# Performance work log

Measured on AMD Instinct MI355X. Metric: run time of the kernel, lower is better.

## Reference

```python
import jax
import jax.numpy as jnp
from jax import lax

D_MODEL = 1024
BATCH = 8
SEQ = 4096
DEPTH = 4

GRID_W = 64
CTX_LEN = 256
N_MIXERS = 2
EXPAND = 2
D_INNER = EXPAND * D_MODEL
RW_HEAD = 64
RW_HEADS = D_INNER // RW_HEAD
R_DECAY = 64
R_AAA = 64
R_MV = 32
HG_DK = 128
HG_HEADS = D_INNER // HG_DK
HG_DV = D_INNER // HG_HEADS
CHUNK = 64
N_RW = (DEPTH + 1) // 2
N_HG = DEPTH // 2
NORM_EPS = 1e-6
LN_X_EPS = 64e-5


def _rmsnorm(x, g):
    xf = x.astype(jnp.float32)
    y = xf * lax.rsqrt(jnp.mean(xf * xf, axis=-1, keepdims=True) + NORM_EPS)
    return (y * g.astype(jnp.float32)).astype(x.dtype)


def _heads(t, n_heads):
    return t.reshape(t.shape[0], t.shape[1], n_heads, t.shape[2] // n_heads)


def _qshift_grid(h, rows):
    b, s, d = h.shape
    q = d // 4
    g = jnp.pad(h.reshape(b, rows, GRID_W, d), ((0, 0), (1, 1), (1, 1), (0, 0)))
    left = g[:, 1:-1, :-2, :q]
    right = g[:, 1:-1, 2:, q:2 * q]
    up = g[:, :-2, 1:-1, 2 * q:3 * q]
    down = g[:, 2:, 1:-1, 3 * q:]
    return jnp.concatenate([left, right, up, down], axis=-1).reshape(b, s, d)


def _shift_seq(h):
    half = h.shape[-1] // 2
    prev = jnp.pad(h[:, :-1, :half], ((0, 0), (1, 0), (0, 0)))
    nxt = jnp.pad(h[:, 1:, half:], ((0, 0), (0, 1), (0, 0)))
    return jnp.concatenate([prev, nxt], axis=-1)


def _rwkv7_features(h, hs, mix, proj, w0, w1, w2, a0, a1, a2, k_k, k_a, v_res, v_first):
    f32 = jnp.float32
    xx = hs - h
    xr, xw, xk, xv, xa, xg = [h + xx * mix[n] for n in range(6)]
    r = xr @ proj[0]
    k = xk @ proj[1]
    v = xv @ proj[2]
    z = jax.nn.silu(xg @ proj[3])
    v_raw = v
    if v_res is not None:
        v0, v1, v2 = v_res
        v = v + (v_first - v) * jax.nn.sigmoid(v0 + (xv @ v1) @ v2)
    kk = _heads(k * k_k, RW_HEADS).astype(f32)
    kk = kk * lax.rsqrt(jnp.maximum(jnp.sum(kk * kk, axis=-1, keepdims=True), 1e-24))
    dirs = []
    for d in range(2):
        u = (w0[d] + jnp.tanh(xw @ w1[d]) @ w2[d]).astype(f32)
        log_w = -jnp.exp(-jax.nn.softplus(-u) - 0.5)
        a = jax.nn.sigmoid((a0[d] + (xa @ a1[d]) @ a2[d]).astype(f32))
        k_d = k.astype(f32) * (1.0 + (a - 1.0) * k_a.astype(f32))
        dirs.append((_heads(log_w, RW_HEADS), _heads(a, RW_HEADS), _heads(k_d, RW_HEADS)))
    return (_heads(r, RW_HEADS).astype(f32), _heads(v, RW_HEADS).astype(f32), z, kk, dirs, v_raw)


def _rwkv7_scan(r, log_w, k, v, kk, a, s0, reverse, emit):
    def step(s, xs):
        w_t, k_t, v_t, kk_t, a_t = xs[:5]
        sa = jnp.einsum('bhvk,bhk->bhv', s, -kk_t)
        s = (s * jnp.exp(w_t)[:, :, None, :] + sa[..., None] * (kk_t * a_t)[:, :, None, :]
             + v_t[..., None] * k_t[:, :, None, :])
        y = jnp.einsum('bhvk,bhk->bhv', s, xs[5]) if emit else None
        return s, y
    xs = (log_w, k, v, kk, a) + ((r,) if emit else ())
    s_last, ys = lax.scan(step, s0, tuple(jnp.moveaxis(t, 1, 0) for t in xs), reverse=reverse)
    return (jnp.moveaxis(ys, 0, 1) if emit else None), s_last


def _rwkv7_out(ys, feats, r_k, ln_w, ln_b, w_o):
    r, v, z, _, dirs, _ = feats
    y = ys[0] + ys[1]
    mu = jnp.mean(y, axis=-1, keepdims=True)
    var = jnp.mean(jnp.square(y - mu), axis=-1, keepdims=True)
    y = (y - mu) * lax.rsqrt(var + LN_X_EPS)
    rk = r_k.astype(jnp.float32).reshape(RW_HEADS, RW_HEAD)
    bonus = sum(jnp.sum(r * kd * rk, axis=-1, keepdims=True) for (_, _, kd) in dirs) * v
    b, t = y.shape[:2]
    y = (y.reshape(b, t, D_INNER) * ln_w.astype(jnp.float32) + ln_b.astype(jnp.float32)
         + bonus.reshape(b, t, D_INNER))
    return (y.astype(z.dtype) * z) @ w_o


def _rwkv7_mixer(h_lat, h_ctx, rows, p, v_res, vf_lat, vf_ctx, ctx_out):
    mix, proj, w_o, w0, w1, w2, a0, a1, a2, k_k, k_a, r_k, ln_w, ln_b = p
    shared = (mix, proj, w0, w1, w2, a0, a1, a2, k_k, k_a, v_res)
    f_ctx = _rwkv7_features(h_ctx, _shift_seq(h_ctx), *shared, vf_ctx)
    f_lat = _rwkv7_features(h_lat, _qshift_grid(h_lat, rows), *shared, vf_lat)
    s0 = jnp.zeros((h_lat.shape[0], RW_HEADS, RW_HEAD, RW_HEAD), jnp.float32)

    def run(f, s_init, emit):
        r, v, _, kk, dirs, _ = f
        outs = [_rwkv7_scan(r, lw, kd, v, kk, a, s_init[d], d == 1, emit)
                for d, (lw, a, kd) in enumerate(dirs)]
        return [o[0] for o in outs], [o[1] for o in outs]

    ys_ctx, s_ctx = run(f_ctx, (s0, s0), ctx_out)
    ys_lat, _ = run(f_lat, s_ctx, True)
    y_lat = _rwkv7_out(ys_lat, f_lat, r_k, ln_w, ln_b, w_o)
    y_ctx = _rwkv7_out(ys_ctx, f_ctx, r_k, ln_w, ln_b, w_o) if ctx_out else None
    return y_lat, y_ctx, f_lat[5], f_ctx[5]


def _hgrn2_features(h, w_in, lb):
    f32 = jnp.float32
    q, f_fwd, f_bwd, i, g = jnp.split(h @ w_in, 5, axis=-1)
    lb = lb.astype(f32)
    dirs = []
    for fl in (f_fwd, f_bwd):
        f = lb + (1.0 - lb) * jax.nn.sigmoid(fl.astype(f32))
        dirs.append((_heads(1.0 - f, HG_HEADS), _heads(jnp.log(f), HG_HEADS)))
    return (_heads(jax.nn.silu(q), HG_HEADS).astype(f32), _heads(i, HG_HEADS).astype(f32), g, dirs)


def _to_chunks(t):
    b, s, h, d = t.shape
    return t.reshape(b, s // CHUNK, CHUNK, h, d).transpose(1, 0, 3, 2, 4)


def _hgrn2_chunk_scan(q, k, v, log_f, s0):
    mask = jnp.tril(jnp.ones((CHUNK, CHUNK), dtype=bool))[:, :, None]

    def step(s, xs):
        q_c, k_c, v_c, lf_c = xs
        cum = jnp.cumsum(lf_c, axis=2)
        diff = jnp.where(mask, cum[:, :, :, None, :] - cum[:, :, None, :, :], -jnp.inf)
        att = jnp.einsum('bhtk,bhsk,bhtsk->bhts', q_c, k_c, jnp.exp(diff))
        y = (jnp.einsum('bhts,bhsv->bhtv', att, v_c)
             + jnp.einsum('bhtk,bhkv->bhtv', q_c * jnp.exp(cum), s))
        last = cum[:, :, -1:, :]
        s = (jnp.exp(last[:, :, 0, :])[..., None] * s
             + jnp.einsum('bhsk,bhsv->bhkv', k_c * jnp.exp(last - cum), v_c))
        return s, y

    s_last, ys = lax.scan(step, s0, tuple(_to_chunks(t) for t in (q, k, v, log_f)))
    nc, b, h, c, d = ys.shape
    return ys.transpose(1, 0, 3, 2, 4).reshape(b, nc * c, h, d), s_last


def _hgrn2_final_state(k, v, log_f):
    cum = jnp.cumsum(log_f, axis=1)
    return jnp.einsum('bthk,bthv->bhkv', k * jnp.exp(cum[:, -1:] - cum), v)


def _hgrn2_out(y, g, gn, w_o):
    y = y * lax.rsqrt(jnp.mean(y * y, axis=-1, keepdims=True) + NORM_EPS) * gn.astype(jnp.float32)
    b, t = y.shape[:2]
    return (y.reshape(b, t, D_INNER).astype(g.dtype) * jax.nn.silu(g)) @ w_o


def _hgrn2_mixer(h_lat, h_ctx, w_in, w_o, gn, lb, ctx_out):
    rev = lambda t: t[:, ::-1]
    q_c, i_c, g_c, dirs_c = _hgrn2_features(h_ctx, w_in, lb)
    q_l, i_l, g_l, dirs_l = _hgrn2_features(h_lat, w_in, lb)
    (k_cf, lf_cf), (k_cb, lf_cb) = dirs_c
    (k_lf, lf_lf), (k_lb, lf_lb) = dirs_l
    if ctx_out:
        s0 = jnp.zeros((h_ctx.shape[0], HG_HEADS, HG_DK, HG_DV), jnp.float32)
        yc_f, s_f = _hgrn2_chunk_scan(q_c, k_cf, i_c, lf_cf, s0)
        yc_b, s_b = _hgrn2_chunk_scan(rev(q_c), rev(k_cb), rev(i_c), rev(lf_cb), s0)
        y_ctx = _hgrn2_out(yc_f + rev(yc_b), g_c, gn, w_o)
    else:
        s_f = _hgrn2_final_state(k_cf, i_c, lf_cf)
        s_b = _hgrn2_final_state(rev(k_cb), rev(i_c), rev(lf_cb))
        y_ctx = None
    yl_f, _ = _hgrn2_chunk_scan(q_l, k_lf, i_l, lf_lf, s_f)
    yl_b, _ = _hgrn2_chunk_scan(rev(q_l), rev(k_lb), rev(i_l), rev(lf_lb), s_b)
    y_lat = _hgrn2_out(yl_f + rev(yl_b), g_l, gn, w_o)
    return y_lat, y_ctx


def setup_inputs(seed: int = 0) -> dict:
    key = jax.random.key(seed)
    ks = iter(jax.random.split(key, 40))
    nrm = lambda shape, scale: scale * jax.random.normal(next(ks), shape, jnp.float32)
    D, DI = D_MODEL, D_INNER
    ramp = (jnp.arange(DI, dtype=jnp.float32) / (DI - 1)) ** 0.9
    return {
        "x": nrm((BATCH, SEQ, D), 1.0),
        "c": nrm((BATCH, D), 1.0),
        "ctx": nrm((BATCH, CTX_LEN, D), 1.0),
        "c_ctx": nrm((D,), 1.0),
        "mod_w": nrm((DEPTH, D, 3 * D), D ** -0.5),
        "mod_b": nrm((DEPTH, 3 * D), 0.01),
        "pre_g": 1.0 + nrm((DEPTH, D), 0.05),
        "post_g": 1.0 + nrm((DEPTH, D), 0.05),
        "rw_mix": jax.random.uniform(next(ks), (N_RW, 6, D), jnp.float32),
        "rw_proj": nrm((N_RW, 4, D, DI), D ** -0.5),
        "rw_wo": nrm((N_RW, DI, D), DI ** -0.5),
        "rw_w0": -6.0 + 5.0 * ramp + nrm((N_RW, 2, DI), 0.1),
        "rw_w1": nrm((N_RW, 2, D, R_DECAY), D ** -0.5),
        "rw_w2": nrm((N_RW, 2, R_DECAY, DI), 0.5 * R_DECAY ** -0.5),
        "rw_a0": nrm((N_RW, 2, DI), 0.1),
        "rw_a1": nrm((N_RW, 2, D, R_AAA), D ** -0.5),
        "rw_a2": nrm((N_RW, 2, R_AAA, DI), R_AAA ** -0.5),
        "rw_v0": nrm((N_RW - 1, DI), 0.1),
        "rw_v1": nrm((N_RW - 1, D, R_MV), D ** -0.5),
        "rw_v2": nrm((N_RW - 1, R_MV, DI), R_MV ** -0.5),
        "rw_kk": 0.85 + nrm((N_RW, DI), 0.05),
        "rw_ka": 1.0 + nrm((N_RW, DI), 0.05),
        "rw_rk": nrm((N_RW, DI), 0.1),
        "rw_lnw": 1.0 + nrm((N_RW, DI), 0.05),
        "rw_lnb": nrm((N_RW, DI), 0.01),
        "hg_win": nrm((N_HG, D, 5 * DI), D ** -0.5),
        "hg_wo": nrm((N_HG, DI, D), DI ** -0.5),
        "hg_gn": 1.0 + nrm((N_HG, HG_DV), 0.05),
        "hg_lb": nrm((DEPTH, DI), 0.1),
    }


def reference(x, c, ctx, c_ctx, mod_w, mod_b, pre_g, post_g, rw_mix, rw_proj, rw_wo, rw_w0, rw_w1,
              rw_w2, rw_a0, rw_a1, rw_a2, rw_v0, rw_v1, rw_v2, rw_kk, rw_ka, rw_rk, rw_lnw, rw_lnb,
              hg_win, hg_wo, hg_gn, hg_lb):
    rows = x.shape[1] // GRID_W
    sc = jax.nn.silu(c)
    scc = jax.nn.silu(c_ctx)
    p_lb = jax.nn.softmax(hg_lb.astype(jnp.float32), axis=0)
    lb_all = jnp.cumsum(p_lb, axis=0) - p_lb[0]
    vf_lat = None
    vf_ctx = None
    for i in range(DEPTH):
        ctx_out = i < DEPTH - 1
        shift, scale, gate = jnp.split(sc @ mod_w[i] + mod_b[i], 3, axis=-1)
        shift_c, scale_c, gate_c = jnp.split(scc @ mod_w[i] + mod_b[i], 3, axis=-1)
        h_lat = _rmsnorm(x, pre_g[i]) * (1.0 + scale[:, None]) + shift[:, None]
        h_ctx = _rmsnorm(ctx, pre_g[i]) * (1.0 + scale_c) + shift_c
        j = i // N_MIXERS
        if i % N_MIXERS == 0:
            p = (rw_mix[j], rw_proj[j], rw_wo[j], rw_w0[j], rw_w1[j], rw_w2[j], rw_a0[j], rw_a1[j],
                 rw_a2[j], rw_kk[j], rw_ka[j], rw_rk[j], rw_lnw[j], rw_lnb[j])
            v_res = None if j == 0 else (rw_v0[j - 1], rw_v1[j - 1], rw_v2[j - 1])
# ... rest of the reference not shown
```

## Files before the change

kernel.hip:

```cpp
#include <hip/hip_runtime.h>
#include <hip/hip_cooperative_groups.h>
#include <cstdio>
#include <cstdint>
namespace cg = cooperative_groups;

typedef unsigned short bf16_t;
using bf16x8 = __attribute__((ext_vector_type(8))) short;
using f32x16 = __attribute__((ext_vector_type(16))) float;
using f32x4 = __attribute__((ext_vector_type(4))) float;
using f2_t = __attribute__((ext_vector_type(2))) float;

constexpr int NB = 8, SEQ = 4096, CTX = 256, TT = 4352, DM = 1024, DI = 2048;
constexpr int GB = 4, NG = NB / GB, NTG = GB * TT;
constexpr int MT = NTG / 128;
constexpr float EPS = 1e-6f;

constexpr size_t OFF_PROJ = 0;
constexpr size_t OFF_RWO = OFF_PROJ + (size_t)2 * 4 * DI * DM;
constexpr size_t OFF_W1 = OFF_RWO + (size_t)2 * DM * DI;
constexpr size_t OFF_A1 = OFF_W1 + (size_t)2 * 128 * DM;
constexpr size_t OFF_V1 = OFF_A1 + (size_t)2 * 128 * DM;
constexpr size_t OFF_V2 = OFF_V1 + (size_t)32 * DM;
constexpr size_t OFF_HWIN = OFF_V2 + (size_t)DI * 32;
constexpr size_t OFF_HWO = OFF_HWIN + (size_t)2 * 5 * DI * DM;
constexpr size_t OFF_W2 = OFF_HWO + (size_t)2 * DM * DI;
constexpr size_t OFF_A2 = OFF_W2 + (size_t)4 * DI * 64;
constexpr size_t WT_TOTAL = OFF_A2 + (size_t)4 * DI * 64;
__device__ bf16_t g_wt[WT_TOTAL];

struct Params {
  const float *x, *c, *ctx, *c_ctx, *mod_w, *mod_b, *pre_g, *post_g, *rw_mix, *rw_proj, *rw_wo, *rw_w0, *rw_w1,
      *rw_w2, *rw_a0, *rw_a1, *rw_a2, *rw_v0, *rw_v1, *rw_v2, *rw_kk, *rw_ka, *rw_rk, *rw_lnw, *rw_lnb, *hg_win,
      *hg_wo, *hg_gn, *hg_lb;
  float* out;
  bf16_t *R, *K, *V, *Z, *WF, *YF, *YB, *VF, *H, *HR, *HR0, *LRW, *LRA, *LRV;
  float *O, *BN, *CTXB, *MODV, *LB;
};

typedef __bf16 hwbf2_t __attribute__((ext_vector_type(2)));
typedef float hwf2_t __attribute__((ext_vector_type(2)));
__device__ __forceinline__ unsigned pack2(float a, float b) {
  hwf2_t f = {a, b};
  hwbf2_t h = __builtin_convertvector(f, hwbf2_t);
  return __builtin_bit_cast(unsigned, h);
}
__device__ __forceinline__ bf16_t f2bf(float f) { return (bf16_t)(pack2(f, f) & 0xffffu); }
__device__ __forceinline__ float bf2f(bf16_t h) { return __uint_as_float(((unsigned)h) << 16); }
__device__ __forceinline__ float lo2f(unsigned u) { return __uint_as_float(u << 16); }
__device__ __forceinline__ float hi2f(unsigned u) { return __uint_as_float(u & 0xffff0000u); }
__device__ __forceinline__ float sigmoidf_(float x) { return 1.f / (1.f + __expf(-x)); }
__device__ __forceinline__ float siluf_(float x) { return x / (1.f + __expf(-x)); }

__device__ __forceinline__ void lds_barrier() { asm volatile("s_waitcnt lgkmcnt(0)\n\ts_barrier" ::: "memory"); }

__device__ __forceinline__ int opaque_tid() { int t = threadIdx.x; asm volatile("" : "+v"(t)); return t; }

template <int CTRL>
__device__ __forceinline__ float dppf(float v) {
  return __int_as_float(__builtin_amdgcn_update_dpp(0, __float_as_int(v), CTRL, 0xf, 0xf, true));
}
__device__ __forceinline__ float red4(float v) { v += dppf<0xB1>(v); v += dppf<0x4E>(v); return v; }
__device__ __forceinline__ float red8(float v) { v = red4(v); v += dppf<0x141>(v); return v; }
__device__ __forceinline__ float red16(float v) { v = red8(v); v += dppf<0x140>(v); return v; }
__device__ __forceinline__ float red64(float v) {
  v = red16(v);
  v += __shfl_xor(v, 16);
  v += __shfl_xor(v, 32);
  return v;
}

__device__ __forceinline__ void unpack8(const uint4& u, float* f) {
  f[0] = lo2f(u.x); f[1] = hi2f(u.x); f[2] = lo2f(u.y); f[3] = hi2f(u.y);
  f[4] = lo2f(u.z); f[5] = hi2f(u.z); f[6] = lo2f(u.w); f[7] = hi2f(u.w);
}
__device__ __forceinline__ uint4 pack8(const float* f) {
  uint4 u; u.x = pack2(f[0], f[1]); u.y = pack2(f[2], f[3]); u.z = pack2(f[4], f[5]); u.w = pack2(f[6], f[7]);
  return u;
}

__device__ __forceinline__ const float* row_in(const Params& p, int b, int t) {
  return t < CTX ? p.ctx + ((size_t)b * CTX + t) * DM : p.x + ((size_t)b * SEQ + (t - CTX)) * DM;
}
__device__ __forceinline__ float* row_cur(const Params& p, int b, int t) {
  return t < CTX ? p.CTXB + ((size_t)b * CTX + t) * DM : p.out + ((size_t)b * SEQ + (t - CTX)) * DM;
}

__device__ __forceinline__ void phase_mod(const Params& p, char* smem) {
  float* red = (float*)smem;
  const int tid = opaque_tid(), cl = tid & 63, kp = tid >> 6;
  for (int task = blockIdx.x; task < 4 * 48; task += gridDim.x) {
    const int l = task / 48, col = (task % 48) * 64 + cl;
    float acc[9];
#pragma unroll
    for (int r = 0; r < 9; ++r) acc[r] = 0.f;
    const float* W = p.mod_w + (size_t)l * DM * 3 * DM + col;
    for (int k = kp * 256; k < kp * 256 + 256; ++k) {
      const float w = W[(size_t)k * 3 * DM];
#pragma unroll
      for (int r = 0; r < 9; ++r) {
        const float cv = r < 8 ? p.c[r * DM + k] : p.c_ctx[k];
        acc[r] += siluf_(cv) * w;
      }
    }
    __syncthreads();
#pragma unroll
    for (int r = 0; r < 9; ++r) red[(kp * 9 + r) * 64 + cl] = acc[r];
    __syncthreads();
    for (int idx = tid; idx < 9 * 64; idx += 256) {
      const int r = idx >> 6, c2 = idx & 63;
      float s = 0.f;
      for (int q = 0; q < 4; ++q) s += red[(q * 9 + r) * 64 + c2];
      const int cc = (task % 48) * 64 + c2;
      p.MODV[((size_t)l * 9 + r) * 3 * DM + cc] = s + p.mod_b[l * 3 * DM + cc];
    }
  }
  for (int cidx = blockIdx.x * 256 + tid; cidx < DI; cidx += gridDim.x * 256) {
    float v[4], m = -1e30f;
    for (int l = 0; l < 4; ++l) { v[l] = p.hg_lb[l * DI + cidx]; m = fmaxf(m, v[l]); }
    float s = 0.f;
    for (int l = 0; l < 4; ++l) { v[l] = __expf(v[l] - m); s += v[l]; }
    float cum = 0.f;
    for (int l = 0; l < 4; ++l) { cum += v[l] / s; p.LB[l * DI + cidx] = cum - v[0] / s; }
  }
}

__device__ __forceinline__ void conv_matrix(const float* __restrict__ src, int K, int N, bf16_t* __restrict__ dst, char* smem) {
  float* ts = (float*)smem;
  const int tid = opaque_tid();
  const int ntn = N / 32, ntile = (K / 64) * ntn;
  for (int tile = blockIdx.x; tile < ntile; tile += gridDim.x) {
    const int k0 = (tile / ntn) * 64, n0 = (tile % ntn) * 32;
    __syncthreads();
#pragma unroll
    for (int i = 0; i < 2; ++i) {
      const int k = (tid >> 3) + 32 * i, n4 = (tid & 7) * 4;
      const float4 v = *(const float4*)(src + (size_t)(k0 + k) * N + n0 + n4);
      ts[k * 33 + n4 + 0] = v.x; ts[k * 33 + n4 + 1] = v.y; ts[k * 33 + n4 + 2] = v.z; ts[k * 33 + n4 + 3] = v.w;
    }
    __syncthreads();
    const int n = tid >> 3, k8 = (tid & 7) * 8;
    float f[8];
#pragma unroll
    for (int e = 0; e < 8; ++e) f[e] = ts[(k8 + e) * 33 + n];
    *(uint4*)(dst + (size_t)(n0 + n) * K + k0 + k8) = pack8(f);
  }
}
__device__ __forceinline__ void phase_wconv(const Params& p, char* smem) {
  for (int m = 0; m < 8; ++m) conv_matrix(p.rw_proj + (size_t)m * DM * DI, DM, DI, g_wt + OFF_PROJ + (size_t)m * DI * DM, smem);
  for (int j = 0; j < 2; ++j) conv_matrix(p.rw_wo + (size_t)j * DI * DM, DI, DM, g_wt + OFF_RWO + (size_t)j * DM * DI, smem);
  for (int m = 0; m < 4; ++m) {
    conv_matrix(p.rw_w1 + (size_t)m * DM * 64, DM, 64, g_wt + OFF_W1 + (size_t)m * 64 * DM, smem);
    conv_matrix(p.rw_a1 + (size_t)m * DM * 64, DM, 64, g_wt + OFF_A1 + (size_t)m * 64 * DM, smem);
  }
  conv_matrix(p.rw_v1, DM, 32, g_wt + OFF_V1, smem);
  for (int m = 0; m < 4; ++m) {
    conv_matrix(p.rw_w2 + (size_t)m * 64 * DI, 64, DI, g_wt + OFF_W2 + (size_t)m * DI * 64, smem);
    conv_matrix(p.rw_a2 + (size_t)m * 64 * DI, 64, DI, g_wt + OFF_A2 + (size_t)m * DI * 64, smem);
  }
  for (int j = 0; j < 2; ++j) conv_matrix(p.hg_win + (size_t)j * DM * 5 * DI, DM, 5 * DI, g_wt + OFF_HWIN + (size_t)j * 5 * DI * DM, smem);
  for (int j = 0; j < 2; ++j) conv_matrix(p.hg_wo + (size_t)j * DI * DM, DI, DM, g_wt + OFF_HWO + (size_t)j * DM * DI, smem);
  for (int idx = blockIdx.x * 256 + opaque_tid(); idx < DI * 32; idx += gridDim.x * 256) {
    const int n = idx >> 5, k = idx & 31;
    g_wt[OFF_V2 + idx] = f2bf(p.rw_v2[(size_t)k * DI + n]);
  }
}

__device__ __forceinline__ void phase_resnorm(const Params& p, int g, int lu, int ln) {
  const int tid = opaque_tid();
  const int lane = tid & 63;
  const int wv = blockIdx.x * 4 + (tid >> 6), nw = gridDim.x * 4;
  for (int tg = wv; tg < NTG; tg += nw) {
    const int bl = tg / TT, t = tg % TT, b = g * GB + bl;
    const bool isctx = t < CTX;
    const int mrow = isctx ? 8 : b;
    float xv[16];
    const float* src = (lu <= 0) ? row_in(p, b, t) : row_cur(p, b, t);
#pragma unroll
    for (int j = 0; j < 4; ++j) {
      const float4 v4 = *(const float4*)(src + j * 256 + lane * 4);
      xv[j * 4 + 0] = v4.x; xv[j * 4 + 1] = v4.y; xv[j * 4 + 2] = v4.z; xv[j * 4 + 3] = v4.w;
    }
    if (lu >= 0 && !(isctx && lu == 3)) {
      float ov[16], ss = 0.f;
      const float* orow = p.O + (size_t)tg * DM;
#pragma unroll
      for (int j = 0; j < 4; ++j) {
        const float4 v4 = *(const float4*)(orow + j * 256 + lane * 4);
        ov[j * 4 + 0] = v4.x; ov[j * 4 + 1] = v4.y; ov[j * 4 + 2] = v4.z; ov[j * 4 + 3] = v4.w;
      }
#pragma unroll
      for (int e = 0; e < 16; ++e) ss += ov[e] * ov[e];
      ss = red64(ss);
      const float rstd = rsqrtf(ss * (1.f / DM) + EPS);
      const float* gate = p.MODV + ((size_t)lu * 9 + mrow) * 3 * DM + 2 * DM;
      const float* pg = p.post_g + lu * DM;
      float* dst = row_cur(p, b, t);
#pragma unroll
      for (int j = 0; j < 4; ++j) {
        const int cc = j * 256 + lane * 4;
        const float4 g4 = *(const float4*)(gate + cc);
        const float4 p4 = *(const float4*)(pg + cc);
        xv[j * 4 + 0] += g4.x * (ov[j * 4 + 0] * rstd * p4.x);
        xv[j * 4 + 1] += g4.y * (ov[j * 4 + 1] * rstd * p4.y);
        xv[j * 4 + 2] += g4.z * (ov[j * 4 + 2] * rstd * p4.z);
        xv[j * 4 + 3] += g4.w * (ov[j * 4 + 3] * rstd * p4.w);
        *(float4*)(dst + cc) = make_float4(xv[j * 4 + 0], xv[j * 4 + 1], xv[j * 4 + 2], xv[j * 4 + 3]);
      }
    }
    if (ln >= 0) {
      for (int pass = 0; pass < (ln == 2 ? 2 : 1); ++pass) {
        const int lp = pass == 0 ? ln : 0;
        bf16_t* hdst = (pass == 0 ? ((ln & 1) == 0 ? p.HR : p.H) : p.HR0) + (size_t)tg * DM;
        if (pass == 1) {
          const float* s0 = row_in(p, b, t);
#pragma unroll
          for (int j = 0; j < 4; ++j) {
            const float4 v4 = *(const float4*)(s0 + j * 256 + lane * 4);
            xv[j * 4 + 0] = v4.x; xv[j * 4 + 1] = v4.y; xv[j * 4 + 2] = v4.z; xv[j * 4 + 3] = v4.w;
          }
        }
        float ss = 0.f;
#pragma unroll
        for (int e = 0; e < 16; ++e) ss += xv[e] * xv[e];
        ss = red64(ss);
        const float rstd = rsqrtf(ss * (1.f / DM) + EPS);
        const float* mv = p.MODV + ((size_t)lp * 9 + mrow) * 3 * DM;
        const float* pg = p.pre_g + lp * DM;
#pragma unroll
        for (int j = 0; j < 4; ++j) {
          const int cc = j * 256 + lane * 4;
          const float4 sh = *(const float4*)(mv + cc);
          const float4 sc = *(const float4*)(mv + DM + cc);
          const float4 p4 = *(const float4*)(pg + cc);
          const float h0 = xv[j * 4 + 0] * rstd * p4.x * (1.f + sc.x) + sh.x;
          const float h1 = xv[j * 4 + 1] * rstd * p4.y * (1.f + sc.y) + sh.y;
          const float h2 = xv[j * 4 + 2] * rstd * p4.z * (1.f + sc.z) + sh.z;
          const float h3 = xv[j * 4 + 3] * rstd * p4.w * (1.f + sc.w) + sh.w;
          uint2 u; u.x = pack2(h0, h1); u.y = pack2(h2, h3);
          *(uint2*)(hdst + cc) = u;
        }
      }
    }
  }
}

constexpr int LDK = 72;
constexpr int TM = 128;

template <int AMODE, class Epi>
__device__ __forceinline__ void gemm_tile(const bf16_t* __restrict__ A, int lda, const float* __restrict__ mix, int m0,
                                          int K, const bf16_t* __restrict__ Bt, int nvalid, char* smem, Epi epi) {
  bf16_t* As = (bf16_t*)smem;
  bf16_t* Bs = As + 2 * TM * LDK;
  float* mixs = (float*)(Bs + 2 * 128 * LDK);
  const int tid = opaque_tid(), lane = tid & 63, w = tid >> 6, wm = w >> 1, wn = w & 1;
  const int lr = lane >> 3, ch = (lane & 7) * 8;
  const int row0 = w * 32 + lr;
  const bf16_t* Ap = A + (size_t)(m0 + row0) * lda + ch;
  const bf16_t* Bp = Bt + (size_t)row0 * K + ch;
  const size_t astep = (size_t)8 * lda, bstep = (size_t)8 * K;
  const int KT = (K + 63) >> 6;
  const int tbase = m0 % TT;
  const bool isctx = tbase < CTX;
  unsigned vmask = 0;
  if (AMODE == 1) {
#pragma unroll
    for (int i = 0; i < 4; ++i) {
      const int t = tbase + row0 + i * 8;
      unsigned m;
      if (isctx) {
        m = (t >= 1 ? 3u : 0u) | (t + 1 < CTX ? 12u : 0u);
      } else {
        const int tl = t - CTX, row = tl >> 6, col = tl & 63;
        m = (col > 0 ? 1u : 0u) | (col < 63 ? 2u : 0u) | (row > 0 ? 4u : 0u) | (row < 63 ? 8u : 0u);
      }
      vmask |= m << (4 * i);
    }
  }

  __syncthreads();
  if (AMODE == 1) *(float4*)(mixs + tid * 4) = *(const float4*)(mix + tid * 4);

  f32x16 acc[2][2];
#pragma unroll
  for (int i = 0; i < 2; ++i)
#pragma unroll
    for (int j = 0; j < 2; ++j)
#pragma unroll
      for (int r = 0; r < 16; ++r) acc[i][j][r] = 0.f;

  uint4 a0, a1, a2, a3, n0, n1, n2, n3, b0, b1, b2, b3;
  auto load_regs = [&](int kt) {
    const int k0 = kt * 64;
    const uint4 z4 = make_uint4(0, 0, 0, 0);
    const bool kval = (k0 + ch) < K;
    const bf16_t* ap = Ap + k0;
    const bf16_t* bp = Bp + k0;
    a0 = z4; if (kval) a0 = *(const uint4*)(ap + 0 * astep);
    a1 = z4; if (kval) a1 = *(const uint4*)(ap + 1 * astep);
    a2 = z4; if (kval) a2 = *(const uint4*)(ap + 2 * astep);
    a3 = z4; if (kval) a3 = *(const uint4*)(ap + 3 * astep);
    b0 = z4; if (kval && (row0 + 0) < nvalid) b0 = *(const uint4*)(bp + 0 * bstep);
    b1 = z4; if (kval && (row0 + 8) < nvalid) b1 = *(const uint4*)(bp + 1 * bstep);
    b2 = z4; if (kval && (row0 + 16) < nvalid) b2 = *(const uint4*)(bp + 2 * bstep);
    b3 = z4; if (kval && (row0 + 24) < nvalid) b3 = *(const uint4*)(bp + 3 * bstep);
    if (AMODE == 1) {
      const int q = k0 >> 8;
      const int nb = isctx ? (q < 2 ? -1 : 1) : (q == 0 ? -1 : (q == 1 ? 1 : (q == 2 ? -64 : 64)));
      const bf16_t* np = ap + (ptrdiff_t)nb * lda;
      const unsigned vm = vmask >> q;
      n0 = z4; if ((vm >> 0) & 1u) n0 = *(const uint4*)(np + 0 * astep);
      n1 = z4; if ((vm >> 4) & 1u) n1 = *(const uint4*)(np + 1 * astep);
      n2 = z4; if ((vm >> 8) & 1u) n2 = *(const uint4*)(np + 2 * astep);
      n3 = z4; if ((vm >> 12) & 1u) n3 = *(const uint4*)(np + 3 * astep);
    }
  };
  auto mix8 = [&](const uint4& hv, const uint4& nv, const float4& ma, const float4& mb) -> uint4 {
    float h[8], n[8];
    unpack8(hv, h); unpack8(nv, n);
    h[0] += (n[0] - h[0]) * ma.x; h[1] += (n[1] - h[1]) * ma.y; h[2] += (n[2] - h[2]) * ma.z; h[3] += (n[3] - h[3]) * ma.w;
    h[4] += (n[4] - h[4]) * mb.x; h[5] += (n[5] - h[5]) * mb.y; h[6] += (n[6] - h[6]) * mb.z; h[7] += (n[7] - h[7]) * mb.w;
    return pack8(h);
  };
  auto store_lds = [&](int kt, int buf) {
    bf16_t* ad = As + (buf * TM + row0) * LDK + ch;
    bf16_t* bd = Bs + (buf * 128 + row0) * LDK + ch;
    if (AMODE == 1) {
      const float4 ma = *(const float4*)(mixs + kt * 64 + ch), mb = *(const float4*)(mixs + kt * 64 + ch + 4);
      *(uint4*)(ad + 0 * LDK) = mix8(a0, n0, ma, mb);
      *(uint4*)(ad + 8 * LDK) = mix8(a1, n1, ma, mb);
      *(uint4*)(ad + 16 * LDK) = mix8(a2, n2, ma, mb);
      *(uint4*)(ad + 24 * LDK) = mix8(a3, n3, ma, mb);
    } else {
      *(uint4*)(ad + 0 * LDK) = a0;
      *(uint4*)(ad + 8 * LDK) = a1;
      *(uint4*)(ad + 16 * LDK) = a2;
      *(uint4*)(ad + 24 * LDK) = a3;
    }
    *(uint4*)(bd + 0 * LDK) = b0;
    *(uint4*)(bd + 8 * LDK) = b1;
    *(uint4*)(bd + 16 * LDK) = b2;
    *(uint4*)(bd + 24 * LDK) = b3;
  };
  auto compute = [&](int buf) {
    const bf16_t* ab = As + (buf * TM + wm * 64 + (lane & 31)) * LDK + (lane >> 5) * 8;
    const bf16_t* bb = Bs + (buf * 128 + wn * 64 + (lane & 31)) * LDK + (lane >> 5) * 8;
#pragma unroll
    for (int kk = 0; kk < 4; ++kk) {
      const bf16x8 af0 = *(const bf16x8*)(ab + kk * 16), af1 = *(const bf16x8*)(ab + 32 * LDK + kk * 16);
      const bf16x8 bf0 = *(const bf16x8*)(bb + kk * 16), bf1 = *(const bf16x8*)(bb + 32 * LDK + kk * 16);
      acc[0][0] = __builtin_amdgcn_mfma_f32_32x32x16_bf16(af0, bf0, acc[0][0], 0, 0, 0);
      acc[0][1] = __builtin_amdgcn_mfma_f32_32x32x16_bf16(af0, bf1, acc[0][1], 0, 0, 0);
      acc[1][0] = __builtin_amdgcn_mfma_f32_32x32x16_bf16(af1, bf0, acc[1][0], 0, 0, 0);
      acc[1][1] = __builtin_amdgcn_mfma_f32_32x32x16_bf16(af1, bf1, acc[1][1], 0, 0, 0);
    }
  };
  load_regs(0);
  lds_barrier();
  store_lds(0, 0);
  if (KT > 1) load_regs(1);
  lds_barrier();
  for (int kt = 0; kt < KT; ++kt) {
    if (kt + 1 < KT) store_lds(kt + 1, (kt + 1) & 1);
    if (kt + 2 < KT) load_regs(kt + 2);
    compute(kt & 1);
    lds_barrier();
  }
  float* Cs = (float*)smem;
#pragma unroll
  for (int i = 0; i < 2; ++i)
#pragma unroll
    for (int j = 0; j < 2; ++j)
#pragma unroll
      for (int r = 0; r < 16; ++r)
        Cs[(wm * 64 + i * 32 + (r & 3) + 8 * (r >> 2) + 4 * (lane >> 5)) * 132 + wn * 64 + j * 32 + (lane & 31)] = acc[i][j][r];
  lds_barrier();
#pragma unroll 2
  for (int it = 0; it < 8; ++it) {
    const int idx = it * 256 + tid, row = idx >> 4, c8 = (idx & 15) * 8;
    const float4 v0 = *(const float4*)(Cs + row * 132 + c8), v1 = *(const float4*)(Cs + row * 132 + c8 + 4);
    float v[8] = {v0.x, v0.y, v0.z, v0.w, v1.x, v1.y, v1.z, v1.w};
    epi(m0 + row, c8, v);
  }
}

__device__ __forceinline__ void phase_rw_proj(const Params& p, int j, char* smem, int zonly, int bid, int nb) {
  const int ntn = zonly ? 16 : (j == 0 ? 50 : 67);
  const float* mixb = p.rw_mix + (size_t)j * 6 * DM;
  for (int tile = bid; tile < MT * ntn; tile += nb) {
    const int mt = tile / ntn, ntl = tile % ntn, m0 = mt * 128;
    const int nt = zonly ? 48 + ntl : (ntl < 48 ? ntl : ntl + 16);
    if (nt < 64) {
      const int pi = nt >> 4, n0 = (nt & 15) * 128;
      const int mi = pi == 0 ? 0 : (pi == 1 ? 2 : (pi == 2 ? 3 : 5));
      const bf16_t* Bw = g_wt + OFF_PROJ + ((size_t)(j * 4 + pi) * DI + n0) * DM;
      bf16_t* dst = pi == 0 ? p.R : (pi == 1 ? p.K : (pi == 2 ? p.V : p.Z));
      if (pi == 3) {
        gemm_tile<1>(p.HR, DM, mixb + mi * DM, m0, DM, Bw, 128, smem,
                     [&](int row, int col, float* v) {
#pragma unroll
        for (int e = 0; e < 8; ++e) v[e] = siluf_(v[e]);
        *(uint4*)(dst + (size_t)row * DI + n0 + col) = pack8(v); });
      } else {
        gemm_tile<1>(p.HR, DM, mixb + mi * DM, m0, DM, Bw, 128, smem,
                     [&](int row, int col, float* v) { *(uint4*)(dst + (size_t)row * DI + n0 + col) = pack8(v); });
      }
    } else if (nt == 64) {
      gemm_tile<1>(p.HR, DM, mixb + 1 * DM, m0, DM, g_wt + OFF_W1 + (size_t)j * 128 * DM, 128, smem,
                   [&](int row, int col, float* v) {
#pragma unroll
        for (int e = 0; e < 8; ++e) v[e] = tanhf(v[e]);
        *(uint4*)(p.LRW + (size_t)row * 128 + col) = pack8(v); });
    } else if (nt == 65) {
      gemm_tile<1>(p.HR, DM, mixb + 4 * DM, m0, DM, g_wt + OFF_A1 + (size_t)j * 128 * DM, 128, smem,
                   [&](int row, int col, float* v) { *(uint4*)(p.LRA + (size_t)row * 128 + col) = pack8(v); });
    } else if (nt == 66) {
      gemm_tile<1>(p.HR, DM, mixb + 3 * DM, m0, DM, g_wt + OFF_V1, 32, smem, [&](int row, int col, float* v) {
        if (col < 32) *(uint4*)(p.LRV + (size_t)row * 32 + col) = pack8(v);
      });
    } else {
      const int n0 = (nt - 67) * 128;
      const bf16_t* Bw = g_wt + OFF_PROJ + ((size_t)2 * DI + n0) * DM;
      gemm_tile<1>(p.HR0, DM, p.rw_mix + 3 * DM, m0, DM, Bw, 128, smem,
                   [&](int row, int col, float* v) { *(uint4*)(p.VF + (size_t)row * DI + n0 + col) = pack8(v); });
    }
  }
}

__device__ __forceinline__ void phase_rw_lr2(const Params& p, int j, char* smem) {
  for (int tile = blockIdx.x; tile < MT * 16; tile += gridDim.x) {
    const int mt = tile / 16, nt = tile % 16, m0 = mt * 128;
    const int n0 = nt * 128;
    const bf16_t* Bw = g_wt + OFF_V2 + (size_t)n0 * 32;
    const float* v0 = p.rw_v0 + n0;
    gemm_tile<0>(p.LRV, 32, nullptr, m0, 32, Bw, 128, smem, [&](int row, int col, float* v) {
      const size_t idx = (size_t)row * DI + n0 + col;
      float vv[8], vf[8];
// ... 354 lines not shown
#pragma unroll
        for (int r = 0; r < 4; ++r) {
          const int t = mi * 16 + (lane >> 4) * 4 + r;
          att[t * SS + s] = f2bf(s <= t ? a4[r] : 0.f);
        }
      }
      lds_barrier();
      {
#pragma unroll
        for (int mh = 0; mh < 2; ++mh) {
          f32x4 y4 = {0.f, 0.f, 0.f, 0.f};
          {
            const bf16x8 af = *(const bf16x8*)(att + (mh * 16 + (lane & 15)) * SS + (lane >> 4) * 8);
            const bf16x8 bf = *(const bf16x8*)(vT + (w * 16 + (lane & 15)) * SS + (lane >> 4) * 8);
            y4 = __builtin_amdgcn_mfma_f32_16x16x32_bf16(af, bf, y4, 0, 0, 0);
          }
#pragma unroll
          for (int kk = 0; kk < 4; ++kk) {
            const bf16x8 af = *(const bf16x8*)(qe + (mh * 16 + (lane & 15)) * QS + kk * 32 + (lane >> 4) * 8);
            const bf16x8 bf = *(const bf16x8*)(ST + (w * 16 + (lane & 15)) * QS + kk * 32 + (lane >> 4) * 8);
            y4 = __builtin_amdgcn_mfma_f32_16x16x32_bf16(af, bf, y4, 0, 0, 0);
          }
#pragma unroll
          for (int r = 0; r < 4; ++r) {
            const int t = mh * 16 + (lane >> 4) * 4 + r;
            const int pos = scan_pos(dir, chunk * HC + t);
            Y[((size_t)bl * TT + pos) * DI + h * 128 + vs * 64 + w * 16 + (lane & 15)] = f2bf(y4[r]);
          }
        }
      }
      lds_barrier();
      {
        float dk[16];
#pragma unroll
        for (int r = 0; r < 16; ++r) dk[r] = dC[w * 32 + (r & 3) + 8 * (r >> 2) + 4 * (lane >> 5)];
#pragma unroll
        for (int nt = 0; nt < 2; ++nt) {
#pragma unroll
          for (int r = 0; r < 16; ++r) sacc[nt][r] *= dk[r];
#pragma unroll
          for (int ks = 0; ks < 2; ++ks) {
            const bf16x8 af = *(const bf16x8*)(kdT + (w * 32 + (lane & 31)) * SS + ks * 16 + (lane >> 5) * 8);
            const bf16x8 bf = *(const bf16x8*)(vT + (nt * 32 + (lane & 31)) * SS + ks * 16 + (lane >> 5) * 8);
            sacc[nt] = __builtin_amdgcn_mfma_f32_32x32x16_bf16(af, bf, sacc[nt], 0, 0, 0);
          }
#pragma unroll
          for (int gq = 0; gq < 4; ++gq) {
            uint2 u;
            u.x = pack2(sacc[nt][gq * 4 + 0], sacc[nt][gq * 4 + 1]);
            u.y = pack2(sacc[nt][gq * 4 + 2], sacc[nt][gq * 4 + 3]);
            *(uint2*)(ST + (nt * 32 + (lane & 31)) * QS + w * 32 + gq * 8 + (lane >> 5) * 4) = u;
          }
        }
      }
    }
    lds_barrier();
  }
}

__device__ __forceinline__ void phase_hg_gate(const Params& p, int j) {
  const int tid = opaque_tid();
  const int c0 = tid * 8;
  float gn[8];
#pragma unroll
  for (int e = 0; e < 8; ++e) gn[e] = p.hg_gn[j * 128 + ((c0 + e) & 127)];
  for (int tg = blockIdx.x; tg < NTG; tg += gridDim.x) {
    const size_t base = (size_t)tg * DI + c0;
    float yf[8], yb[8], z[8];
    unpack8(*(const uint4*)(p.YF + base), yf); unpack8(*(const uint4*)(p.YB + base), yb);
    unpack8(*(const uint4*)(p.Z + base), z);
    float y[8], s2 = 0.f;
#pragma unroll
    for (int e = 0; e < 8; ++e) { y[e] = yf[e] + yb[e]; s2 += y[e] * y[e]; }
    const float rstd = rsqrtf(red16(s2) * (1.f / 128.f) + EPS);
#pragma unroll
    for (int e = 0; e < 8; ++e) y[e] = y[e] * rstd * gn[e] * z[e];
    *(uint4*)(p.YF + base) = pack8(y);
  }
}

__global__ void __launch_bounds__(256, 2) fwd_megakernel(Params p) {
  cg::grid_group grid = cg::this_grid();
  __shared__ __attribute__((aligned(16))) char smem[78 * 1024];
  phase_mod(p, smem);
  phase_wconv(p, smem);
  grid.sync();
  for (int g = 0; g < NG; ++g) {
    for (int layer = 0; layer < 4; ++layer) {
      phase_resnorm(p, g, layer - 1, layer);
      grid.sync();
      const int j = layer >> 1;
      if ((layer & 1) == 0) {
        phase_rw_proj(p, j, smem, 0, blockIdx.x, gridDim.x);
        grid.sync();
        if (j == 1) { phase_rw_lr2(p, j, smem); grid.sync(); }
        if (gridDim.x >= 2 * GB * 64) {
          if (blockIdx.x < GB * 64) phase_rw_scan(p, j, smem);
          else phase_rw_proj(p, j, smem, 1, blockIdx.x - GB * 64, gridDim.x - GB * 64);
        } else {
          phase_rw_scan(p, j, smem);
          phase_rw_proj(p, j, smem, 1, blockIdx.x, gridDim.x);
        }
        grid.sync();
        phase_rw_gate(p, j);
        grid.sync();
        phase_out(p, g_wt + OFF_RWO + (size_t)j * DM * DI, smem);
        grid.sync();
      } else {
        phase_hg_proj(p, j, smem);
        grid.sync();
        phase_hg_scan(p, layer, smem);
        grid.sync();
        phase_hg_gate(p, j);
        grid.sync();
        phase_out(p, g_wt + OFF_HWO + (size_t)j * DM * DI, smem);
        grid.sync();
      }
    }
    phase_resnorm(p, g, 3, -1);
    grid.sync();
  }
}

extern "C" void kernel_launch(void* const* d_in, const int* in_sizes, int n_in, void* d_out, int out_size, void* d_ws,
                              size_t ws_size, hipStream_t stream) {
  static int grid_blocks = 0;
  if (!grid_blocks) {
    int dev = 0, cus = 0, per_cu = 0;
    hipGetDevice(&dev);
    hipDeviceGetAttribute(&cus, hipDeviceAttributeMultiprocessorCount, dev);
    hipOccupancyMaxActiveBlocksPerMultiprocessor(&per_cu, fwd_megakernel, 256, 0);
    if (per_cu > 2) per_cu = 2;
    grid_blocks = cus * per_cu;
  }
  Params p{};
  const float** fp = (const float**)&p;
  for (int i = 0; i < 29; ++i) fp[i] = (const float*)d_in[i];
  p.out = (float*)d_out;
  char* w = (char*)d_ws;
  size_t off = 0;
  auto take = [&](size_t bytes) { char* r = w + off; off += (bytes + 255) & ~(size_t)255; return r; };
  const size_t DIW = (size_t)NTG * DI * 2;
  p.R = (bf16_t*)take(DIW); p.K = (bf16_t*)take(DIW); p.V = (bf16_t*)take(DIW); p.Z = (bf16_t*)take(DIW);
  p.WF = (bf16_t*)take(DIW); p.YF = (bf16_t*)take(DIW); p.YB = (bf16_t*)take(DIW);
  p.VF = p.YF;
  p.H = p.YB;
  p.HR = p.WF; p.HR0 = p.WF + (size_t)NTG * DM;
  p.LRW = (bf16_t*)take((size_t)NTG * 128 * 2); p.LRA = (bf16_t*)take((size_t)NTG * 128 * 2);
  p.LRV = (bf16_t*)take((size_t)NTG * 32 * 2);
  p.O = (float*)p.R;
  p.BN = (float*)take((size_t)2 * NTG * 32 * 4);
  p.CTXB = (float*)take((size_t)NB * CTX * DM * 4);
  p.MODV = (float*)take((size_t)4 * 9 * 3 * DM * 4);
  p.LB = (float*)take((size_t)4 * DI * 4);
  if (off > ws_size) { fprintf(stderr, "workspace too small: need %zu have %zu\n", off, ws_size); return; }
  void* args[] = {&p};
  hipError_t e = hipLaunchCooperativeKernel((void*)fwd_megakernel, dim3(grid_blocks), dim3(256), args, 0, stream);
  if (e != hipSuccess) fprintf(stderr, "cooperative launch failed: %s (grid %d)\n", hipGetErrorString(e), grid_blocks);
}
```

Baseline: 16.53 ms.

## Use hierarchical per-XCD grid barrier and fp16 MFMA for RWKV projections

Replaces the cooperative-groups grid.sync between phases with a custom two-level barrier: blocks first gather per XCD, then one representative per XCD meets at a top-level counter. This aims to cut cross-die atomic traffic on every phase boundary. Separately, the RWKV input projections now use fp16 weights, fp16 token-shift mixing and fp16 MFMA instead of bf16, with activations clamped to the fp16 range. That saves unpack/repack work in the A-tile build but carries overflow and precision risk, and the barrier adds spin-timeout logic plus a per-launch memset.

```diff
diff --git a/kernel.hip b/kernel.hip
--- a/kernel.hip
+++ b/kernel.hip
@@ -35,6 +35,7 @@
   float* out;
   bf16_t *R, *K, *V, *Z, *WF, *YF, *YB, *VF, *H, *HR, *HR0, *LRW, *LRA, *LRV;
   float *O, *BN, *CTXB, *MODV, *LB;
+  unsigned* bar;
 };
 
 typedef __bf16 hwbf2_t __attribute__((ext_vector_type(2)));
@@ -46,6 +47,21 @@
 }
 __device__ __forceinline__ bf16_t f2bf(float f) { return (bf16_t)(pack2(f, f) & 0xffffu); }
 __device__ __forceinline__ float bf2f(bf16_t h) { return __uint_as_float(((unsigned)h) << 16); }
+typedef _Float16 h2_t __attribute__((ext_vector_type(2)));
+using f16x8 = __attribute__((ext_vector_type(8))) _Float16;
+__device__ __forceinline__ unsigned pack2h(float a, float b) {
+  h2_t h = {(_Float16)a, (_Float16)b};
+  return __builtin_bit_cast(unsigned, h);
+}
+__device__ __forceinline__ uint4 pack8h(const float* f) {
+  uint4 u; u.x = pack2h(f[0], f[1]); u.y = pack2h(f[2], f[3]); u.z = pack2h(f[4], f[5]); u.w = pack2h(f[6], f[7]);
+  return u;
+}
+__device__ __forceinline__ unsigned mixh2(unsigned h, unsigned n, unsigned m) {
+  const h2_t hv = __builtin_bit_cast(h2_t, h), nv = __builtin_bit_cast(h2_t, n), mv = __builtin_bit_cast(h2_t, m);
+  const h2_t r = hv + (nv - hv) * mv;
+  return __builtin_bit_cast(unsigned, r);
+}
 __device__ __forceinline__ float lo2f(unsigned u) { return __uint_as_float(u << 16); }
 __device__ __forceinline__ float hi2f(unsigned u) { return __uint_as_float(u & 0xffff0000u); }
 __device__ __forceinline__ float sigmoidf_(float x) { return 1.f / (1.f + __expf(-x)); }
@@ -78,6 +94,69 @@
   return u;
 }
 
+
+#define XB_TMO      128
+#define XB_XCNT(j)  (256  + 64 * (j))
+#define XB_XSUB(j)  (1280 + 64 * (j))
+#define XB_XGEN(j)  (2304 + 64 * (j))
+#define XB_TOP      3328
+#define XB_TOPGEN   3392
+#define XCD_BAR_WORDS 3456
+#define XB_SPIN_CAP (1u << 23)
+#define LAS __attribute__((address_space(3)))
+__device__ __forceinline__ unsigned xb_ld(unsigned* p)              { return __hip_atomic_load(p, __ATOMIC_RELAXED, __HIP_MEMORY_SCOPE_AGENT); }
+__device__ __forceinline__ unsigned xb_add(unsigned* p, unsigned v) { return __hip_atomic_fetch_add(p, v, __ATOMIC_RELAXED, __HIP_MEMORY_SCOPE_AGENT); }
+__device__ __forceinline__ unsigned xb_xcc_id() { return (unsigned)__builtin_amdgcn_s_getreg((3 << 11) | 20) & 0xFu; }
+#define XB_SPIN(cond, bar) do { unsigned _sp = 0; while (cond) { __builtin_amdgcn_s_sleep(1); \
+    if ((++_sp & 255u) == 0u) { if (xb_ld(&(bar)[XB_TMO])) break; if (_sp > XB_SPIN_CAP) { atomicAdd(&(bar)[XB_TMO], 1u); break; } } } } while (0)
+struct XcdBarrier { unsigned* bar; unsigned x; volatile LAS unsigned* st; };
+__device__ __forceinline__ XcdBarrier xcd_barrier_post(unsigned* bar, volatile LAS unsigned* st) {
+  XcdBarrier b; b.bar = bar; b.x = xb_xcc_id(); b.st = st;
+  if (threadIdx.x == 0) (void)xb_add(&bar[XB_XCNT(b.x)], 1u);
+  return b;
+}
+__device__ __forceinline__ void xcd_barrier_complete(unsigned* bar, unsigned x, unsigned& nloc, unsigned& nx) {
+  const unsigned G = gridDim.x * gridDim.y * gridDim.z;
+  unsigned sum, cnt, mine, sp = 0u;
+  for (;;) {
+    sum = 0u; cnt = 0u; mine = 0u;
+#pragma unroll
+    for (unsigned j = 0; j < 16; ++j) { const unsigned c = xb_ld(&bar[XB_XCNT(j)]); sum += c; cnt += (c > 0u) ? 1u : 0u; mine = (j == x) ? c : mine; }
+    if (sum == G) break;
+    __builtin_amdgcn_s_sleep(1);
+    if ((++sp & 255u) == 0u) { if (xb_ld(&bar[XB_TMO])) break; if (sp > XB_SPIN_CAP) { atomicAdd(&bar[XB_TMO], 1u); break; } }
+  }
+  nloc = mine > 0u ? mine : 1u; nx = cnt > 0u ? cnt : 1u;
+}
+__device__ __forceinline__ void xcd_barrier(const XcdBarrier& b) {
+  asm volatile("s_waitcnt vmcnt(0)" ::: "memory");
+  __syncthreads();
+  if (threadIdx.x == 0) {
+    unsigned* bar = b.bar;
+    __builtin_amdgcn_s_waitcnt(0);
+    unsigned nloc = b.st[0], nx = b.st[1];
+    if (nloc == 0u) { xcd_barrier_complete(bar, b.x, nloc, nx); b.st[0] = nloc; b.st[1] = nx; }
+    const unsigned old = xb_add(&bar[XB_XSUB(b.x)], 1u);
+    const unsigned gen = old / nloc;
+    if (old + 1u == (gen + 1u) * nloc) {
+      __builtin_amdgcn_fence(__ATOMIC_RELEASE, "agent");
+      asm volatile("s_waitcnt vmcnt(0)" ::: "memory");
+      const unsigned og = xb_add(&bar[XB_TOP], 1u);
+      const unsigned tg = og / nx;
+      if (og + 1u == (tg + 1u) * nx) xb_add(&bar[XB_TOPGEN], 1u);
+      else XB_SPIN(xb_ld(&bar[XB_TOPGEN]) == tg, bar);
+      __builtin_amdgcn_fence(__ATOMIC_ACQUIRE, "agent");
+      xb_add(&bar[XB_XGEN(b.x)], 1u);
+      asm volatile("s_waitcnt vmcnt(0)" ::: "memory");
+    } else {
+      XB_SPIN(xb_ld(&bar[XB_XGEN(b.x)]) == gen, bar);
+      __builtin_amdgcn_fence(__ATOMIC_ACQUIRE, "agent");
+      asm volatile("s_waitcnt vmcnt(0)" ::: "memory");
+    }
+  }
+  __syncthreads();
+}
+
 __device__ __forceinline__ const float* row_in(const Params& p, int b, int t) {
   return t < CTX ? p.ctx + ((size_t)b * CTX + t) * DM : p.x + ((size_t)b * SEQ + (t - CTX)) * DM;
 }
@@ -124,7 +203,7 @@
   }
 }
 
-__device__ __forceinline__ void conv_matrix(const float* __restrict__ src, int K, int N, bf16_t* __restrict__ dst, char* smem) {
+__device__ __forceinline__ void conv_matrix(const float* __restrict__ src, int K, int N, bf16_t* __restrict__ dst, char* smem, bool f16out = false) {
   float* ts = (float*)smem;
   const int tid = opaque_tid();
   const int ntn = N / 32, ntile = (K / 64) * ntn;
@@ -142,17 +221,17 @@
     float f[8];
 #pragma unroll
     for (int e = 0; e < 8; ++e) f[e] = ts[(k8 + e) * 33 + n];
-    *(uint4*)(dst + (size_t)(n0 + n) * K + k0 + k8) = pack8(f);
+    *(uint4*)(dst + (size_t)(n0 + n) * K + k0 + k8) = f16out ? pack8h(f) : pack8(f);
   }
 }
 __device__ __forceinline__ void phase_wconv(const Params& p, char* smem) {
-  for (int m = 0; m < 8; ++m) conv_matrix(p.rw_proj + (size_t)m * DM * DI, DM, DI, g_wt + OFF_PROJ + (size_t)m * DI * DM, smem);
+  for (int m = 0; m < 8; ++m) conv_matrix(p.rw_proj + (size_t)m * DM * DI, DM, DI, g_wt + OFF_PROJ + (size_t)m * DI * DM, smem, true);
   for (int j = 0; j < 2; ++j) conv_matrix(p.rw_wo + (size_t)j * DI * DM, DI, DM, g_wt + OFF_RWO + (size_t)j * DM * DI, smem);
   for (int m = 0; m < 4; ++m) {
-    conv_matrix(p.rw_w1 + (size_t)m * DM * 64, DM, 64, g_wt + OFF_W1 + (size_t)m * 64 * DM, smem);
-    conv_matrix(p.rw_a1 + (size_t)m * DM * 64, DM, 64, g_wt + OFF_A1 + (size_t)m * 64 * DM, smem);
-  }
-  conv_matrix(p.rw_v1, DM, 32, g_wt + OFF_V1, smem);
+    conv_matrix(p.rw_w1 + (size_t)m * DM * 64, DM, 64, g_wt + OFF_W1 + (size_t)m * 64 * DM, smem, true);
+    conv_matrix(p.rw_a1 + (size_t)m * DM * 64, DM, 64, g_wt + OFF_A1 + (size_t)m * 64 * DM, smem, true);
+  }
+  conv_matrix(p.rw_v1, DM, 32, g_wt + OFF_V1, smem, true);
   for (int m = 0; m < 4; ++m) {
     conv_matrix(p.rw_w2 + (size_t)m * 64 * DI, 64, DI, g_wt + OFF_W2 + (size_t)m * DI * 64, smem);
     conv_matrix(p.rw_a2 + (size_t)m * 64 * DI, 64, DI, g_wt + OFF_A2 + (size_t)m * DI * 64, smem);
@@ -236,7 +315,14 @@
           const float h1 = xv[j * 4 + 1] * rstd * p4.y * (1.f + sc.y) + sh.y;
           const float h2 = xv[j * 4 + 2] * rstd * p4.z * (1.f + sc.z) + sh.z;
           const float h3 = xv[j * 4 + 3] * rstd * p4.w * (1.f + sc.w) + sh.w;
-          uint2 u; u.x = pack2(h0, h1); u.y = pack2(h2, h3);
+          uint2 u;
+          if ((ln & 1) == 0) {
+            const float L = 60000.f;
+            u.x = pack2h(fminf(fmaxf(h0, -L), L), fminf(fmaxf(h1, -L), L));
+            u.y = pack2h(fminf(fmaxf(h2, -L), L), fminf(fmaxf(h3, -L), L));
+          } else {
+            u.x = pack2(h0, h1); u.y = pack2(h2, h3);
+          }
           *(uint2*)(hdst + cc) = u;
         }
       }
@@ -279,7 +365,10 @@
   }
 
   __syncthreads();
-  if (AMODE == 1) *(float4*)(mixs + tid * 4) = *(const float4*)(mix + tid * 4);
+  if (AMODE == 1) {
+    const float4 m4 = *(const float4*)(mix + tid * 4);
+    ((uint2*)mixs)[tid] = make_uint2(pack2h(m4.x, m4.y), pack2h(m4.z, m4.w));
+  }
 
   f32x16 acc[2][2];
 #pragma unroll
@@ -315,22 +404,20 @@
       n3 = z4; if ((vm >> 12) & 1u) n3 = *(const uint4*)(np + 3 * astep);
     }
   };
-  auto mix8 = [&](const uint4& hv, const uint4& nv, const float4& ma, const float4& mb) -> uint4 {
-    float h[8], n[8];
-    unpack8(hv, h); unpack8(nv, n);
-    h[0] += (n[0] - h[0]) * ma.x; h[1] += (n[1] - h[1]) * ma.y; h[2] += (n[2] - h[2]) * ma.z; h[3] += (n[3] - h[3]) * ma.w;
-    h[4] += (n[4] - h[4]) * mb.x; h[5] += (n[5] - h[5]) * mb.y; h[6] += (n[6] - h[6]) * mb.z; h[7] += (n[7] - h[7]) * mb.w;
-    return pack8(h);
+  auto mix8 = [&](const uint4& hv, const uint4& nv, const uint4& mv) -> uint4 {
+    uint4 o;
+    o.x = mixh2(hv.x, nv.x, mv.x); o.y = mixh2(hv.y, nv.y, mv.y); o.z = mixh2(hv.z, nv.z, mv.z); o.w = mixh2(hv.w, nv.w, mv.w);
+    return o;
   };
   auto store_lds = [&](int kt, int buf) {
     bf16_t* ad = As + (buf * TM + row0) * LDK + ch;
     bf16_t* bd = Bs + (buf * 128 + row0) * LDK + ch;
     if (AMODE == 1) {
-      const float4 ma = *(const float4*)(mixs + kt * 64 + ch), mb = *(const float4*)(mixs + kt * 64 + ch + 4);
-      *(uint4*)(ad + 0 * LDK) = mix8(a0, n0, ma, mb);
-      *(uint4*)(ad + 8 * LDK) = mix8(a1, n1, ma, mb);
-      *(uint4*)(ad + 16 * LDK) = mix8(a2, n2, ma, mb);
-      *(uint4*)(ad + 24 * LDK) = mix8(a3, n3, ma, mb);
+      const uint4 mv = *(const uint4*)((const bf16_t*)mixs + kt * 64 + ch);
+      *(uint4*)(ad + 0 * LDK) = mix8(a0, n0, mv);
+      *(uint4*)(ad + 8 * LDK) = mix8(a1, n1, mv);
+      *(uint4*)(ad + 16 * LDK) = mix8(a2, n2, mv);
+      *(uint4*)(ad + 24 * LDK) = mix8(a3, n3, mv);
     } else {
       *(uint4*)(ad + 0 * LDK) = a0;
       *(uint4*)(ad + 8 * LDK) = a1;
@@ -349,10 +436,19 @@
     for (int kk = 0; kk < 4; ++kk) {
       const bf16x8 af0 = *(const bf16x8*)(ab + kk * 16), af1 = *(const bf16x8*)(ab + 32 * LDK + kk * 16);
       const bf16x8 bf0 = *(const bf16x8*)(bb + kk * 16), bf1 = *(const bf16x8*)(bb + 32 * LDK + kk * 16);
-      acc[0][0] = __builtin_amdgcn_mfma_f32_32x32x16_bf16(af0, bf0, acc[0][0], 0, 0, 0);
-      acc[0][1] = __builtin_amdgcn_mfma_f32_32x32x16_bf16(af0, bf1, acc[0][1], 0, 0, 0);
-      acc[1][0] = __builtin_amdgcn_mfma_f32_32x32x16_bf16(af1, bf0, acc[1][0], 0, 0, 0);
-      acc[1][1] = __builtin_amdgcn_mfma_f32_32x32x16_bf16(af1, bf1, acc[1][1], 0, 0, 0);
+      if (AMODE == 1) {
+        const f16x8 ha0 = __builtin_bit_cast(f16x8, af0), ha1 = __builtin_bit_cast(f16x8, af1);
+        const f16x8 hb0 = __builtin_bit_cast(f16x8, bf0), hb1 = __builtin_bit_cast(f16x8, bf1);
+        acc[0][0] = __builtin_amdgcn_mfma_f32_32x32x16_f16(ha0, hb0, acc[0][0], 0, 0, 0);
+        acc[0][1] = __builtin_amdgcn_mfma_f32_32x32x16_f16(ha0, hb1, acc[0][1], 0, 0, 0);
+        acc[1][0] = __builtin_amdgcn_mfma_f32_32x32x16_f16(ha1, hb0, acc[1][0], 0, 0, 0);
+        acc[1][1] = __builtin_amdgcn_mfma_f32_32x32x16_f16(ha1, hb1, acc[1][1], 0, 0, 0);
+      } else {
+        acc[0][0] = __builtin_amdgcn_mfma_f32_32x32x16_bf16(af0, bf0, acc[0][0], 0, 0, 0);
+        acc[0][1] = __builtin_amdgcn_mfma_f32_32x32x16_bf16(af0, bf1, acc[0][1], 0, 0, 0);
+        acc[1][0] = __builtin_amdgcn_mfma_f32_32x32x16_bf16(af1, bf0, acc[1][0], 0, 0, 0);
+        acc[1][1] = __builtin_amdgcn_mfma_f32_32x32x16_bf16(af1, bf1, acc[1][1], 0, 0, 0);
+      }
     }
   };
   load_regs(0);
@@ -873,18 +969,22 @@
 __global__ void __launch_bounds__(256, 2) fwd_megakernel(Params p) {
   cg::grid_group grid = cg::this_grid();
   __shared__ __attribute__((aligned(16))) char smem[78 * 1024];
+  __shared__ uint4 xb_words;
+  if (threadIdx.x == 0) xb_words = make_uint4(0u, 0u, 0u, 0u);
+  __syncthreads();
+  XcdBarrier xb = xcd_barrier_post(p.bar, (volatile LAS unsigned*)&xb_words);
   phase_mod(p, smem);
   phase_wconv(p, smem);
   grid.sync();
   for (int g = 0; g < NG; ++g) {
     for (int layer = 0; layer < 4; ++layer) {
       phase_resnorm(p, g, layer - 1, layer);
-      grid.sync();
+      xcd_barrier(xb);
       const int j = layer >> 1;
       if ((layer & 1) == 0) {
         phase_rw_proj(p, j, smem, 0, blockIdx.x, gridDim.x);
-        grid.sync();
-        if (j == 1) { phase_rw_lr2(p, j, smem); grid.sync(); }
+        xcd_barrier(xb);
+        if (j == 1) { phase_rw_lr2(p, j, smem); xcd_barrier(xb); }
         if (gridDim.x >= 2 * GB * 64) {
           if (blockIdx.x < GB * 64) phase_rw_scan(p, j, smem);
           else phase_rw_proj(p, j, smem, 1, blockIdx.x - GB * 64, gridDim.x - GB * 64);
@@ -892,24 +992,24 @@
           phase_rw_scan(p, j, smem);
           phase_rw_proj(p, j, smem, 1, blockIdx.x, gridDim.x);
         }
-        grid.sync();
+        xcd_barrier(xb);
         phase_rw_gate(p, j);
-        grid.sync();
+        xcd_barrier(xb);
         phase_out(p, g_wt + OFF_RWO + (size_t)j * DM * DI, smem);
-        grid.sync();
+        xcd_barrier(xb);
       } else {
         phase_hg_proj(p, j, smem);
-        grid.sync();
+        xcd_barrier(xb);
         phase_hg_scan(p, layer, smem);
-        grid.sync();
+        xcd_barrier(xb);
         phase_hg_gate(p, j);
-        grid.sync();
+        xcd_barrier(xb);
         phase_out(p, g_wt + OFF_HWO + (size_t)j * DM * DI, smem);
-        grid.sync();
+        xcd_barrier(xb);
       }
     }
     phase_resnorm(p, g, 3, -1);
-    grid.sync();
+    xcd_barrier(xb);
   }
 }
 
@@ -944,7 +1044,9 @@
   p.CTXB = (float*)take((size_t)NB * CTX * DM * 4);
   p.MODV = (float*)take((size_t)4 * 9 * 3 * DM * 4);
   p.LB = (float*)take((size_t)4 * DI * 4);
+  p.bar = (unsigned*)take((size_t)XCD_BAR_WORDS * 4);
   if (off > ws_size) { fprintf(stderr, "workspace too small: need %zu have %zu\n", off, ws_size); return; }
+  hipMemsetAsync(p.bar, 0, (size_t)XCD_BAR_WORDS * 4, stream);
   void* args[] = {&p};
   hipError_t e = hipLaunchCooperativeKernel((void*)fwd_megakernel, dim3(grid_blocks), dim3(256), args, 0, stream);
   if (e != hipSuccess) fprintf(stderr, "cooperative launch failed: %s (grid %d)\n", hipGetErrorString(e), grid_blocks);
```

New measurement: 14.45 ms. 12.6% less time.
